# Performance work log

Measured on AMD Instinct MI355X. Metric: run time of the kernel, lower is better.

The kernel has to match this reference:

```python
"""Hybrid decoder trunk: DEPTH layers, each with four parallel token-mixer head groups and a SwiGLU FFN.

Every sub-layer uses sandwich RMSNorm. One combined input projection feeds all mixers:
  A  chunked causal spatial-gating MLP (gMLP)
  B  Conformer convolution module (causal)
  C  native sparse attention with compressed, selected and sliding-window branches
  D  multi-scale causal pooling mixer
The four outputs are concatenated into one output projection.

Input:  x (BATCH, SEQ, D_MODEL) float32.
Output: (BATCH, SEQ, D_MODEL).
"""
import jax, jax.numpy as jnp
from jax import lax
import numpy as np

D_MODEL = 1024
BATCH = 16
SEQ = 2048
DEPTH = 4

N_MIXERS = 4
GW = D_MODEL // N_MIXERS
HEAD_DIM = 64
SG_HEADS = GW // HEAD_DIM
SG_CHUNK = 128
CONV_WIDTH = 31
NSA_HEADS = GW // HEAD_DIM
CMP_BLOCK = 32
CMP_STRIDE = 16
SLC_BLOCK = 64
SLC_TOPK = 8
WIN = 512
Q_BLOCK = 128
FORCE_BONUS = 1e4
NEG = -1e30
POOL_WINDOWS = (2, 4, 8, 16)
POOL_GROUP = GW // len(POOL_WINDOWS)
FFN_HIDDEN = -(-8 * D_MODEL // (3 * 256)) * 256
RMS_EPS = 1e-6
LN_EPS = 1e-5
IN_SIZES = (GW, GW, GW, GW, GW, 6 * HEAD_DIM, 3 * NSA_HEADS, GW)
IN_COLS = sum(IN_SIZES)


def rmsnorm(x, g):
    xf = x.astype(jnp.float32)
    r = lax.rsqrt(jnp.mean(xf * xf, axis=-1, keepdims=True) + RMS_EPS)
    return (xf * r).astype(x.dtype) * g


def layernorm(x, g, b):
    xf = x.astype(jnp.float32)
    mu = jnp.mean(xf, axis=-1, keepdims=True)
    var = jnp.mean(jnp.square(xf - mu), axis=-1, keepdims=True)
    return ((xf - mu) * lax.rsqrt(var + LN_EPS)).astype(x.dtype) * g + b


def spatial_gating(u, v, ln_g, w_s, b_s):
    B, S, _ = u.shape
    nc = S // SG_CHUNK
    v = layernorm(v, ln_g, jnp.zeros((), v.dtype))
    v = v.reshape(B, nc, SG_CHUNK, SG_HEADS, HEAD_DIM)
    w = jnp.tril(w_s)
    sv = jnp.einsum('hts,bcshd->bcthd', w, v) + b_s.T[None, None, :, :, None]
    return u * sv.reshape(B, S, GW)


def conformer_conv(a, gate, w_dw, b_dw, ln_g, ln_b, w_pw, b_pw):
    h = a * jax.nn.sigmoid(gate)
    h = lax.conv_general_dilated(
        h, w_dw[:, None, :], window_strides=(1,), padding=[(CONV_WIDTH - 1, 0)],
        dimension_numbers=('NWC', 'WIO', 'NWC'), feature_group_count=GW) + b_dw
    h = jax.nn.silu(layernorm(h, ln_g, ln_b))
    return h @ w_pw + b_pw


def nsa_mixer(q, kv, gate_logits, pos_k, pos_v, w1k, w2k, w1v, w2v):
    B, S, _ = q.shape
    H, D = NSA_HEADS, HEAD_DIM
    dt = q.dtype
    q = q.reshape(B, S, H, D) * (D ** -0.5)
    k_c, v_c, k_s, v_s, k_w, v_w = jnp.split(kv, 6, axis=-1)
    pos = np.arange(S)

    n_cmp = (S - CMP_BLOCK) // CMP_STRIDE + 1
    blk_idx = np.arange(n_cmp)[:, None] * CMP_STRIDE + np.arange(CMP_BLOCK)[None, :]

    def compress(t, pe, w1, w2):
        tb = (t[:, blk_idx] + pe).reshape(B, n_cmp, CMP_BLOCK * D)
        return jax.nn.silu(tb @ w1) @ w2

    kc = compress(k_c, pos_k, w1k, w2k)
    vc = compress(v_c, pos_v, w1v, w2v)
    cmp_end = np.arange(n_cmp) * CMP_STRIDE + CMP_BLOCK - 1
    cmask = cmp_end[None, :] <= pos[:, None]
    has_cmp = cmask.any(axis=-1)[:, None]
    s = jnp.einsum('bshd,bcd->bhsc', q, kc).astype(jnp.float32)
    p_cmp = jnp.where(has_cmp, jax.nn.softmax(jnp.where(cmask, s, NEG), axis=-1), 0.0)
    o_cmp = jnp.einsum('bhsc,bcd->bshd', p_cmp.astype(dt), vc)

    n_slc = S // SLC_BLOCK
    c_start = np.arange(n_cmp) * CMP_STRIDE
    j_start = np.arange(n_slc) * SLC_BLOCK
    overlap = ((c_start[:, None] <= j_start[None, :] + SLC_BLOCK - 1)
               & (c_start[:, None] + CMP_BLOCK - 1 >= j_start[None, :])).astype(np.float32)
    imp = jnp.einsum('bhsc,cj->bsj', p_cmp, overlap)
    cur = pos // SLC_BLOCK
    jj = np.arange(n_slc)[None, :]
    valid_blk = j_start[None, :] <= pos[:, None]
    forced = (jj == 0) | (jj == cur[:, None]) | (jj == cur[:, None] - 1)
    score = jnp.where(valid_blk, imp + jnp.where(forced, FORCE_BONUS, 0.0), NEG)
    k_sel = min(SLC_TOPK, n_slc)
    top_val, top_idx = lax.top_k(score, k_sel)
    sel_ok = top_val > NEG / 2

    nb = S // Q_BLOCK
    qb = q.reshape(B, nb, Q_BLOCK, H, D).transpose(1, 0, 2, 3, 4)
    ib = top_idx.reshape(B, nb, Q_BLOCK, k_sel).transpose(1, 0, 2, 3)
    okb = sel_ok.reshape(B, nb, Q_BLOCK, k_sel).transpose(1, 0, 2, 3)
    qposb = jnp.arange(S).reshape(nb, Q_BLOCK)

    def sel_block(args):
        qc, ic, okc, qp = args
        tok = ic[..., None] * SLC_BLOCK + jnp.arange(SLC_BLOCK)
        kg = jax.vmap(lambda t, i: t[i])(k_s, tok)
        vg = jax.vmap(lambda t, i: t[i])(v_s, tok)
        m = okc[..., None] & (tok <= qp[None, :, None, None])
        sc = jnp.einsum('bqhd,bqkld->bhqkl', qc, kg).astype(jnp.float32)
        sc = jnp.where(m[:, None], sc, NEG).reshape(B, H, Q_BLOCK, k_sel * SLC_BLOCK)
        pr = jax.nn.softmax(sc, axis=-1).reshape(B, H, Q_BLOCK, k_sel, SLC_BLOCK)
        return jnp.einsum('bhqkl,bqkld->bqhd', pr.astype(dt), vg)

    o_slc = lax.map(sel_block, (qb, ib, okb, qposb))
    o_slc = o_slc.transpose(1, 0, 2, 3, 4).reshape(B, S, H, D)

    kpad = jnp.pad(k_w, ((0, 0), (WIN, 0), (0, 0)))
    vpad = jnp.pad(v_w, ((0, 0), (WIN, 0), (0, 0)))
    band = np.arange(nb)[:, None] * Q_BLOCK + np.arange(WIN + Q_BLOCK)[None, :]
    kb = kpad[:, band]
    vb = vpad[:, band]
    rel = np.arange(WIN + Q_BLOCK)[None, :] - WIN - np.arange(Q_BLOCK)[:, None]
    wmask = ((rel <= 0) & (rel > -WIN))[None] & ((band - WIN) >= 0)[:, None, :]
    qw = q.reshape(B, nb, Q_BLOCK, H, D)
    sw = jnp.einsum('bnqhd,bnkd->bhnqk', qw, kb).astype(jnp.float32)
    pw = jax.nn.softmax(jnp.where(wmask, sw, NEG), axis=-1)
    o_win = jnp.einsum('bhnqk,bnkd->bnqhd', pw.astype(dt), vb).reshape(B, S, H, D)

    g = jax.nn.sigmoid(gate_logits.reshape(B, S, H, 3))
    o = g[..., 0:1] * o_cmp + g[..., 1:2] * o_slc + g[..., 2:3] * o_win
    return o.reshape(B, S, GW)


def pool_mixer(xd, w_pool, scale):
    B, S, _ = xd.shape
    xf = xd.astype(jnp.float32)
    cs = jnp.pad(jnp.cumsum(xf, axis=1), ((0, 0), (1, 0), (0, 0)))
    t1 = np.arange(1, S + 1)
    outs = []
    for gi, w in enumerate(POOL_WINDOWS):
        sl = slice(gi * POOL_GROUP, (gi + 1) * POOL_GROUP)
        lo = np.maximum(t1 - w, 0)
        cnt = np.minimum(t1, w).astype(np.float32)
        mean = (cs[:, 1:, sl] - cs[:, lo, sl]) / cnt[None, :, None]
        outs.append((mean - xf[..., sl]).astype(xd.dtype) @ w_pool[gi])
    return jnp.concatenate(outs, axis=-1) * scale


def hybrid_layer(x, g_pre_mix, g_post_mix, g_pre_ffn, g_post_ffn, w_in,
                 sg_ln_g, sg_w, sg_b, cv_w, cv_b, cv_ln_g, cv_ln_b, cv_pw, cv_pw_b,
                 cmp_pos_k, cmp_pos_v, cmp_w1_k, cmp_w2_k, cmp_w1_v, cmp_w2_v,
                 pool_w, pool_scale, w_out, ffn_w_gu, ffn_w_down):
    h = rmsnorm(x, g_pre_mix)
    z = h @ w_in
    offs = [int(o) for o in np.cumsum(IN_SIZES)[:-1]]
    a_u, a_v, b_a, b_g, c_q, c_kv, c_gate, d_in = jnp.split(z, offs, axis=-1)
    y_a = spatial_gating(a_u, a_v, sg_ln_g, sg_w, sg_b)
    y_b = conformer_conv(b_a, b_g, cv_w, cv_b, cv_ln_g, cv_ln_b, cv_pw, cv_pw_b)
    y_c = nsa_mixer(c_q, c_kv, c_gate, cmp_pos_k, cmp_pos_v, cmp_w1_k, cmp_w2_k, cmp_w1_v, cmp_w2_v)
    y_d = pool_mixer(d_in, pool_w, pool_scale)
    mix = jnp.concatenate([y_a, y_b, y_c, y_d], axis=-1) @ w_out
    x = x + rmsnorm(mix, g_post_mix)
    h = rmsnorm(x, g_pre_ffn)
    gate, up = jnp.split(h @ ffn_w_gu, 2, axis=-1)
    f = (jax.nn.silu(gate) * up) @ ffn_w_down
    return x + rmsnorm(f, g_post_ffn)


def setup_inputs(seed: int = 0) -> dict:
    key = jax.random.key(seed)
    ks = jax.random.split(key, 32)
    f32 = jnp.float32

    def nrm(k, shape, scale):
        return jax.random.normal(k, shape, f32) * scale

    def gain(k, shape):
        return 1.0 + nrm(k, shape, 0.05)

    L = DEPTH
    return {
        'x': nrm(ks[0], (BATCH, SEQ, D_MODEL), 1.0),
        'g_pre_mix': gain(ks[1], (L, D_MODEL)),
        'g_post_mix': gain(ks[2], (L, D_MODEL)),
        'g_pre_ffn': gain(ks[3], (L, D_MODEL)),
        'g_post_ffn': gain(ks[4], (L, D_MODEL)),
        'w_in': nrm(ks[5], (L, D_MODEL, IN_COLS), D_MODEL ** -0.5),
        'sg_ln_g': gain(ks[6], (L, GW)),
        'sg_w': nrm(ks[7], (L, SG_HEADS, SG_CHUNK, SG_CHUNK), SG_CHUNK ** -0.5),
        'sg_b': 1.0 + nrm(ks[8], (L, SG_HEADS, SG_CHUNK), 0.01),
        'cv_w': nrm(ks[9], (L, CONV_WIDTH, GW), CONV_WIDTH ** -0.5),
        'cv_b': nrm(ks[10], (L, GW), 0.01),
        'cv_ln_g': gain(ks[11], (L, GW)),
        'cv_ln_b': nrm(ks[12], (L, GW), 0.01),
        'cv_pw': nrm(ks[13], (L, GW, GW), GW ** -0.5),
        'cv_pw_b': nrm(ks[14], (L, GW), 0.01),
        'cmp_pos_k': nrm(ks[15], (L, CMP_BLOCK, HEAD_DIM), 0.1),
        'cmp_pos_v': nrm(ks[16], (L, CMP_BLOCK, HEAD_DIM), 0.1),
        'cmp_w1_k': nrm(ks[17], (L, CMP_BLOCK * HEAD_DIM, HEAD_DIM), (CMP_BLOCK * HEAD_DIM) ** -0.5),
        'cmp_w2_k': nrm(ks[18], (L, HEAD_DIM, HEAD_DIM), HEAD_DIM ** -0.5),
        'cmp_w1_v': nrm(ks[19], (L, CMP_BLOCK * HEAD_DIM, HEAD_DIM), (CMP_BLOCK * HEAD_DIM) ** -0.5),
        'cmp_w2_v': nrm(ks[20], (L, HEAD_DIM, HEAD_DIM), HEAD_DIM ** -0.5),
        'pool_w': nrm(ks[21], (L, len(POOL_WINDOWS), POOL_GROUP, POOL_GROUP), POOL_GROUP ** -0.5),
        'pool_scale': gain(ks[22], (L, GW)),
        'w_out': nrm(ks[23], (L, D_MODEL, D_MODEL), D_MODEL ** -0.5),
        'ffn_w_gu': nrm(ks[24], (L, D_MODEL, 2 * FFN_HIDDEN), D_MODEL ** -0.5),
        'ffn_w_down': nrm(ks[25], (L, FFN_HIDDEN, D_MODEL), FFN_HIDDEN ** -0.5),
    }


def reference(x, g_pre_mix, g_post_mix, g_pre_ffn, g_post_ffn, w_in,
              sg_ln_g, sg_w, sg_b, cv_w, cv_b, cv_ln_g, cv_ln_b, cv_pw, cv_pw_b,
              cmp_pos_k, cmp_pos_v, cmp_w1_k, cmp_w2_k, cmp_w1_v, cmp_w2_v,
              pool_w, pool_scale, w_out, ffn_w_gu, ffn_w_down):
    for l in range(DEPTH):
        x = hybrid_layer(x, g_pre_mix[l], g_post_mix[l], g_pre_ffn[l], g_post_ffn[l], w_in[l],
                         sg_ln_g[l], sg_w[l], sg_b[l], cv_w[l], cv_b[l], cv_ln_g[l], cv_ln_b[l],
                         cv_pw[l], cv_pw_b[l], cmp_pos_k[l], cmp_pos_v[l], cmp_w1_k[l], cmp_w2_k[l],
                         cmp_w1_v[l], cmp_w2_v[l], pool_w[l], pool_scale[l], w_out[l],
                         ffn_w_gu[l], ffn_w_down[l])
    return x
```

## Files before the change

### kernel.hip

```cpp
#include <hip/hip_runtime.h>
#include <hip/hip_cooperative_groups.h>
#include <cstdio>
#include <cstdint>
namespace cg = cooperative_groups;
namespace pg8 {
#define PG8_LAS __attribute__((address_space(3)))
typedef unsigned short bf16_t;
typedef short bf16x8 __attribute__((ext_vector_type(8)));
typedef float f32x4 __attribute__((ext_vector_type(4)));
typedef unsigned u32x4 __attribute__((ext_vector_type(4)));
constexpr int BM = 256, BK = 64, HALF = 128, HTB = HALF * BK * 2  , STAGE_BYTES = 8 * HTB, NXCD = 8, WGM = 8;

__host__ __device__ __forceinline__ int lds_byte(int r, int c) { const int st = (r >> 4) * 2 + (c >> 5), rr = r & 15, cc = c & 31, ob = rr * 64 + cc * 2; return st * 1024 + (ob ^ (((ob >> 9) & 1) << 5)); }
__host__ __device__ __forceinline__ void stage_rc(int b, int& R, int& C) { const int st = b / 1024, sb = b % 1024, swz = sb ^ (((sb >> 9) & 1) << 5); R = (st >> 1) * 16 + swz / 64; C = (st & 1) * 32 + (swz % 64) / 2; }
__host__ __device__ __forceinline__ int perm32(int rho) { const int n = rho >> 4, i = rho & 15; return 8 * (i >> 2) + 4 * n + (i & 3); }

struct Unit { int pm, pn; };
struct Gemm { const bf16_t* A; const bf16_t* Bt; int M, N, K; };

struct StaticOrder {
    int nM, nN, nwg, G, c;
    __host__ __device__ void init(int M, int N, int G_, int c_) { nM = M / BM; nN = N / BM; nwg = nM * nN; G = G_; c = c_; }
    __host__ __device__ bool next(int i, Unit& u) const {
        const long L = (long)i * G + c; if (L >= nwg) return false;
// ... 63 lines not shown
        const int row0 = u.pm * BM + wr * 64 + fr, col0 = u.pn * HALF + wc * 32 + 8 * fq;
#pragma unroll
        for (int ai = 0; ai < 2; ++ai)
#pragma unroll
            for (int m = 0; m < 4; ++m) { bf16_t* rowp = O + (size_t)(row0 + ai * HALF + m * 16) * ldc + col0;
                const float r = rs[row0 + ai * HALF + m * 16];
                float h[8];
#pragma unroll
                for (int n = 0; n < 2; ++n)
#pragma unroll
                    for (int e = 0; e < 4; ++e) { const float g = acc[ai][0][m][n][e] * r, up = acc[ai][1][m][n][e] * r;
                        h[n * 4 + e] = g * __builtin_amdgcn_rcpf(1.0f + __builtin_amdgcn_exp2f(-1.4426950408889634f * g)) * up; }
                u32x4 w; w.x = cvt_pk_bf16(h[0], h[1]); w.y = cvt_pk_bf16(h[2], h[3]); w.z = cvt_pk_bf16(h[4], h[5]); w.w = cvt_pk_bf16(h[6], h[7]);
                *(u32x4*)rowp = w; }
    }
};
struct EpiBf16RS {
    static constexpr bool PERM = true, AFTER_DRAIN = false;
    bf16_t* O; int ldc; const float* rs;
    __device__ __forceinline__ void operator()(const f32x4 (&acc)[2][2][4][2], const Unit& u, int wr, int wc, int fr, int fq) const {
        const int row0 = u.pm * BM + wr * 64 + fr, col0 = u.pn * BM + wc * 32 + 8 * fq;
#pragma unroll
        for (int ai = 0; ai < 2; ++ai)
#pragma unroll
            for (int m = 0; m < 4; ++m) { bf16_t* rowp = O + (size_t)(row0 + ai * HALF + m * 16) * ldc + col0; const float r = rs[row0 + ai * HALF + m * 16];
#pragma unroll
                for (int bj = 0; bj < 2; ++bj) { const f32x4 v0 = acc[ai][bj][m][0] * r, v1 = acc[ai][bj][m][1] * r;
                    u32x4 w; w.x = cvt_pk_bf16(v0[0], v0[1]); w.y = cvt_pk_bf16(v0[2], v0[3]); w.z = cvt_pk_bf16(v1[0], v1[1]); w.w = cvt_pk_bf16(v1[2], v1[3]);
                    *(u32x4*)(rowp + bj * HALF) = w; } }
    }
};
template <class Epi, class Sched, bool ALIGN_EPI = false, bool SP2 = false>
__device__ __forceinline__ void gemm_phase(PG8_LAS unsigned char* lds, const Gemm g, const Sched& S, const Epi& E) {
    const int tid = threadIdx.x, wid = __builtin_amdgcn_readfirstlane(tid >> 6), lane = tid & 63, wr = wid >> 2, wc = wid & 3, fr = lane & 15, fq = lane >> 4;
    const int K = g.K, nt = K / BK;
    unsigned voffA[2], voffB[2];
#pragma unroll
    for (int i = 0; i < 2; ++i) { int R, C; stage_rc(tid * 16 + i * 8192, R, C); const int Rb = Epi::PERM ? ((R & ~31) + perm32(R & 31)) : R;
        voffA[i] = (unsigned)(R * K + C) * 2u; voffB[i] = (unsigned)(Rb * K + C) * 2u; }
    const size_t kstep = (size_t)(BK * 2);
    const size_t hstep = (size_t)HALF * K * 2;
    const size_t tstep = 2 * hstep;
    const unsigned ldsw = (unsigned)wid * 1024u;
    const int aoff = lds_byte(wr * 64 + fr, fq * 8), boff = lds_byte(wc * 32 + fr, fq * 8);
#define PG8_SA(b, h) (((b) * 2 + (h)) * HTB)
#define PG8_SB(b, h) ((4 + (b) * 2 + (h)) * HTB)
#define PG8_STAGE(bufoff, gbase, voff) do { _Pragma("unroll") for (int _i = 0; _i < 2; ++_i) \
        __builtin_amdgcn_global_load_lds((const unsigned*)((const char*)(gbase) + (voff)[_i]), (PG8_LAS unsigned*)(lds + (bufoff) + ldsw + _i * 8192), 16, 0, 0); } while (0)
#define PG8_LDA(dst, b, h) do { _Pragma("unroll") for (int m = 0; m < 4; ++m) _Pragma("unroll") for (int k = 0; k < 2; ++k) dst[m][k] = *(const PG8_LAS bf16x8*)(lds + PG8_SA(b, h) + aoff + m * 2048 + k * 1024); } while (0)
#define PG8_LDB(dst, b, h) do { _Pragma("unroll") for (int n = 0; n < 2; ++n) _Pragma("unroll") for (int k = 0; k < 2; ++k) dst[n][k] = *(const PG8_LAS bf16x8*)(lds + PG8_SB(b, h) + boff + n * 2048 + k * 1024); } while (0)
#define PG8_MMA(ai, bj, At, Bt) do { __builtin_amdgcn_s_setprio(1); _Pragma("unroll") for (int m = 0; m < 4; ++m) _Pragma("unroll") for (int n = 0; n < 2; ++n) _Pragma("unroll") for (int k = 0; k < 2; ++k) \
        acc[ai][bj][m][n] = __builtin_amdgcn_mfma_f32_16x16x32_bf16(Bt[n][k], At[m][k], acc[ai][bj][m][n], 0, 0, 0); __builtin_amdgcn_s_setprio(0); } while (0)
#define PG8_WAIT_V(n) asm volatile("s_waitcnt vmcnt(" #n ")" ::: "memory")
#define PG8_WAIT_L(n) asm volatile("s_waitcnt lgkmcnt(" #n ")" ::: "memory")
#define PG8_BAR __builtin_amdgcn_s_barrier()
#define PG8_SCHED __builtin_amdgcn_sched_barrier(0)
    Unit cur, nxt; int ui = 0;
    if (!S.next(0, cur)) return;
    f32x4 acc[2][2][4][2];
#pragma unroll
    for (int a = 0; a < 2; ++a)
#pragma unroll
        for (int b = 0; b < 2; ++b)
#pragma unroll
            for (int m = 0; m < 4; ++m)
#pragma unroll
                for (int n = 0; n < 2; ++n) acc[a][b][m][n] = (f32x4){0.f, 0.f, 0.f, 0.f};
// ... 540 lines not shown
    __builtin_amdgcn_sched_barrier(0);
    if (HA && ma) {
#pragma unroll
        for (int nt = 0; nt < 4; ++nt)
#pragma unroll
            for (int rg = 0; rg < 4; ++rg) s[nt][rg] = okA(16 * nt + 4 * q + rg) ? s[nt][rg] : -1e30f; }
    if (HB && mb) {
#pragma unroll
        for (int nt = 0; nt < 4; ++nt)
#pragma unroll
            for (int rg = 0; rg < 4; ++rg) s[4 + nt][rg] = okB(16 * nt + 4 * q + rg) ? s[4 + nt][rg] : -1e30f; }
    float mx = m_run;
#pragma unroll
    for (int nt = N0; nt < N1; ++nt)
#pragma unroll
        for (int rg = 0; rg < 4; ++rg) mx = fmaxf(mx, s[nt][rg]);
    mx = fmaxf(mx, __shfl_xor(mx, 16)); mx = fmaxf(mx, __shfl_xor(mx, 32));
    if (__ballot(mx != m_run) != 0ull) {
        const float sc = __builtin_amdgcn_exp2f(m_run - mx); m_run = mx; o5 = o5 * sc;
#pragma unroll
        for (int dt = 0; dt < 4; ++dt) o[dt] = o[dt] * sc; }
#pragma unroll
    for (int nt = N0; nt < N1; ++nt)
#pragma unroll
        for (int rg = 0; rg < 4; ++rg) s[nt][rg] = __builtin_amdgcn_exp2f(s[nt][rg] - mx);
    const unsigned onesw = (fr == 0) ? 0x3f803f80u : 0u; const v4u vones = (v4u){onesw, onesw, onesw, onesw};
#pragma unroll
    for (int k2 = K0; k2 < K1; ++k2) { v4u pf; pf.x = pk2(s[2 * k2][0], s[2 * k2][1]); pf.y = pk2(s[2 * k2][2], s[2 * k2][3]); pf.z = pk2(s[2 * k2 + 1][0], s[2 * k2 + 1][1]); pf.w = pk2(s[2 * k2 + 1][2], s[2 * k2 + 1][3]);
        o5 = mfma16(vones, pf, o5);
#pragma unroll
        for (int dt = 0; dt < 4; ++dt) { v4u vf; vf.x = vfa[k2][dt].x; vf.y = vfa[k2][dt].y; vf.z = vfb[k2][dt].x; vf.w = vfb[k2][dt].y; o[dt] = mfma16(vf, pf, o[dt]); } }
}

__device__ __forceinline__ void nsa_attn(ArgP A, int l, int item, LAS unsigned char* lds, int tid, int wave, int lane, int dry = 0) {
    const bf16* Z = (const bf16*)(A->ws + WS_Z); bf16* MIX = (bf16*)(A->ws + WS_MIX);
    const bf16* VTS = (const bf16*)(A->ws + WS_VTS); const bf16* VTW = (const bf16*)(A->ws + WS_VTW);
    const bf16* KC = (const bf16*)(A->ws + WS_KC); const bf16* VCT = (const bf16*)(A->ws + WS_VCT);
    const int jq = item >> 8, ib = item & 255, b = 2 * (ib & 7) + ((ib >> 3) & 1), a = ib >> 4;
    const int tau = (jq == 0) ? a : (jq == 1) ? 31 - a : (jq == 2) ? 32 + a : 63 - a;
    const int t0 = 32 * tau;
    LAS bf16* TB = (LAS bf16*)lds;
    LAS bf16* KT = TB; LAS bf16* VT = TB + 9216;
    LAS float* PS = (LAS float*)(lds + 71680) + wave * (16 * 132);
    LAS float* IMP = (LAS float*)(lds + 139264) + wave * 128;
    LAS unsigned* WANY = (LAS unsigned*)(lds + 143360);
    const int fr = lane & 15, q = lane >> 4, tt = fr >> 2, hh = fr & 3;
    const int t = t0 + 4 * wave + tt; const size_t grow = (size_t)b * SEQ + t;
    const int skey = tid >> 3, spc = tid & 7;
    const int curb = t0 >> 6, wlo = (t0 >= 511) ? ((t0 - 511) >> 6) : 0;
    const bf16* kbase = Z + ((size_t)b * SEQ + skey) * ZC + 8 * spc;
    const size_t vbase = ((size_t)b * 64 + skey) * SEQ + 8 * spc;
    const v4u zero4 = (v4u){0u, 0u, 0u, 0u};
    v4u kr[2], vr[2];
    kr[0] = *(const v4u*)(kbase + ZC_KS); vr[0] = *(const v4u*)(VTS + vbase);
    if (curb > 0) { kr[1] = *(const v4u*)(kbase + (size_t)(64 * curb) * ZC + ZC_KS); vr[1] = *(const v4u*)(VTS + vbase + 64 * curb); } else { kr[1] = zero4; vr[1] = zero4; }
    v4u qf[2];
#pragma unroll
    for (int ks = 0; ks < 2; ++ks) { const v4u w = *(const v4u*)(Z + grow * ZC + ZC_Q + 64 * hh + 32 * ks + 8 * q);
        const float qs = 0.125f * 1.4426950408889634f;
        qf[ks].x = pk2(bflo(w.x) * qs, bfhi(w.x) * qs); qf[ks].y = pk2(bflo(w.y) * qs, bfhi(w.y) * qs);
        qf[ks].z = pk2(bflo(w.z) * qs, bfhi(w.z) * qs); qf[ks].w = pk2(bflo(w.w) * qs, bfhi(w.w) * qs); }
    const float g0 = sigmoidf_(bf2f(Z[grow * ZC + ZC_G + 3 * hh + 0])), g1 = sigmoidf_(bf2f(Z[grow * ZC + ZC_G + 3 * hh + 1])), g2 = sigmoidf_(bf2f(Z[grow * ZC + ZC_G + 3 * hh + 2]));
#pragma unroll
    for (int x = 0; x < 2; ++x) { const int pi = tid + 512 * x;
        { const int c = pi >> 3, pc = pi & 7; *(LAS v4u*)(KT + c * 72 + 8 * pc) = *(const v4u*)(KC + ((size_t)b * 128 + c) * 64 + 8 * pc); }
        { const int c = pi >> 3, pc = pi & 7; const v4u w = *(const v4u*)(VCT + ((size_t)b * 128 + c) * 64 + 8 * pc); LAS bf16* vp = VT + (8 * pc) * 136 + c;
            vp[0] = (bf16)(w.x & 0xffffu); vp[136] = (bf16)(w.x >> 16); vp[272] = (bf16)(w.y & 0xffffu); vp[408] = (bf16)(w.y >> 16);
            vp[544] = (bf16)(w.z & 0xffffu); vp[680] = (bf16)(w.z >> 16); vp[816] = (bf16)(w.w & 0xffffu); vp[952] = (bf16)(w.w >> 16); } }
    __syncthreads();
    f32x4 facc[4];
    unsigned long long bal0, bal1;
    {
        f32x4 s[8];
#pragma unroll
        for (int nt = 0; nt < 8; ++nt) { const v4u k0 = *(const LAS v4u*)(KT + (16 * nt + fr) * 72 + 8 * q), k1 = *(const LAS v4u*)(KT + (16 * nt + fr) * 72 + 32 + 8 * q);
            s[nt] = mfma16(k0, qf[0], (f32x4){0.f, 0.f, 0.f, 0.f}); s[nt] = mfma16(k1, qf[1], s[nt]); }
        float mx = -1e30f;
#pragma unroll
        for (int nt = 0; nt < 8; ++nt)
#pragma unroll
            for (int rg = 0; rg < 4; ++rg) { const int c = 16 * nt + 4 * q + rg; const float v = (16 * c + 31 <= t) ? s[nt][rg] : -1e30f; s[nt][rg] = v; mx = fmaxf(mx, v); }
        mx = fmaxf(mx, __shfl_xor(mx, 16)); mx = fmaxf(mx, __shfl_xor(mx, 32));
        float sum = 0.f;
#pragma unroll
        for (int nt = 0; nt < 8; ++nt)
#pragma unroll
            for (int rg = 0; rg < 4; ++rg) { const float p = (s[nt][rg] > -5e29f) ? __builtin_amdgcn_exp2f(s[nt][rg] - mx) : 0.f; s[nt][rg] = p; sum += p; }
        sum += __shfl_xor(sum, 16); sum += __shfl_xor(sum, 32);
        const float inv = (t >= 31) ? 1.0f / sum : 0.f;
#pragma unroll
        for (int nt = 0; nt < 8; ++nt) { s[nt] = s[nt] * inv; *(LAS f32x4*)(PS + fr * 132 + 16 * nt + 4 * q) = s[nt]; }
        f32x4 oc[4];
#pragma unroll
        for (int dt = 0; dt < 4; ++dt) oc[dt] = (f32x4){0.f, 0.f, 0.f, 0.f};
#pragma unroll
        for (int k2 = 0; k2 < 4; ++k2) { v4u pf; pf.x = pk2(s[2 * k2][0], s[2 * k2][1]); pf.y = pk2(s[2 * k2][2], s[2 * k2][3]); pf.z = pk2(s[2 * k2 + 1][0], s[2 * k2 + 1][1]); pf.w = pk2(s[2 * k2 + 1][2], s[2 * k2 + 1][3]);
#pragma unroll
            for (int dt = 0; dt < 4; ++dt) { const v2u va = *(const LAS v2u*)(VT + (16 * dt + fr) * 136 + 32 * k2 + 4 * q), vb = *(const LAS v2u*)(VT + (16 * dt + fr) * 136 + 32 * k2 + 16 + 4 * q);
                v4u vf; vf.x = va.x; vf.y = va.y; vf.z = vb.x; vf.w = vb.y; oc[dt] = mfma16(vf, pf, oc[dt]); } }
#pragma unroll
        for (int dt = 0; dt < 4; ++dt) facc[dt] = oc[dt] * g0;
        LDS_WAIT();
        const int tt2 = lane >> 4, jl = lane & 15, t2 = t0 + 4 * wave + tt2, cur = t2 >> 6;
        float key[2];
#pragma unroll
        for (int x = 0; x < 2; ++x) { const int j = jl + 16 * x; float im = 0.f;
#pragma unroll
            for (int i = 0; i < 5; ++i) { const int c = 4 * j - 1 + i;
                if (c >= 0 && c <= 126) { im += PS[(4 * tt2 + 0) * 132 + c]; im += PS[(4 * tt2 + 1) * 132 + c]; im += PS[(4 * tt2 + 2) * 132 + c]; im += PS[(4 * tt2 + 3) * 132 + c]; } }
            const bool valid = j <= cur, forced = (j == 0) | (j == cur) | (j == cur - 1);
            key[x] = valid ? (forced ? im + 1e4f : im) : -1e30f; IMP[tt2 * 32 + j] = key[x]; }
        LDS_WAIT();
        int rk0 = 0, rk1 = 0;
        f32x4 kq[8];
#pragma unroll
        for (int i = 0; i < 8; ++i) kq[i] = *(const LAS f32x4*)(IMP + tt2 * 32 + 4 * i);
#pragma unroll
        for (int j2 = 0; j2 < 32; ++j2) { const float k2 = kq[j2 >> 2][j2 & 3];
            rk0 += ((k2 > key[0]) || (k2 == key[0] && j2 < jl)) ? 1 : 0; rk1 += ((k2 > key[1]) || (k2 == key[1] && j2 < jl + 16)) ? 1 : 0; }
        const bool sel0 = (jl <= cur) && rk0 < 8, sel1 = (jl + 16 <= cur) && rk1 < 8;
        bal0 = __ballot(sel0); bal1 = __ballot(sel1);
    }
    const unsigned msk = (unsigned)((bal0 >> (16 * tt)) & 0xffffull) | ((unsigned)((bal1 >> (16 * tt)) & 0xffffull) << 16);
    unsigned wany = 0;
#pragma unroll
    for (int x = 0; x < 4; ++x) wany |= (unsigned)((bal0 >> (16 * x)) & 0xffffull) | ((unsigned)((bal1 >> (16 * x)) & 0xffffull) << 16);
    if (lane == 0) WANY[wave] = wany;
#define ATT_PUT(buf) do { LAS bf16* Kn_ = TB + (buf) * 17920; LAS bf16* Vn_ = Kn_ + 9216; \
        *(LAS v4u*)(Kn_ + skey * 72 + 8 * spc) = kr[0]; *(LAS v4u*)(Kn_ + (64 + skey) * 72 + 8 * spc) = kr[1]; \
        *(LAS v4u*)(Vn_ + skey * 136 + 8 * spc) = vr[0]; *(LAS v4u*)(Vn_ + skey * 136 + 64 + 8 * spc) = vr[1]; } while (0)
    ATT_PUT(1);
    __syncthreads();
    unsigned uni = 0;
#pragma unroll
    for (int w = 0; w < 8; ++w) uni |= WANY[w];
    if (dry & 2) return;
    unsigned rem = uni & ~1u & ~(1u << curb); int gph = 0, gj = wlo;
    int cph = 0, cja = 0, cjb = (curb > 0) ? curb : -1, tb = 1;
    int nph, nja, njb;
#define ATT_NEXT() do { if (gph == 0 && rem == 0u) gph = 1; \
        if (gph == 0) { nph = 0; nja = __builtin_ctz(rem); rem &= rem - 1u; if (rem) { njb = __builtin_ctz(rem); rem &= rem - 1u; } else njb = -1; } \
        else if (gph == 1 && gj <= curb) { nph = 1; nja = gj++; if (gj <= curb) njb = gj++; else njb = -1; } \
        else { gph = 2; nph = 2; nja = 0; njb = -1; } } while (0)
    ATT_NEXT();
    float m_run = -1e4f; f32x4 o5 = (f32x4){0.f, 0.f, 0.f, 0.f}; f32x4 o[4];
#pragma unroll
    for (int dt = 0; dt < 4; ++dt) o[dt] = (f32x4){0.f, 0.f, 0.f, 0.f};
    while (cph != 2) {
        if (nph != 2) { const int kc = nph ? ZC_KW : ZC_KS; const bf16* vsrc = nph ? VTW : VTS;
            kr[0] = *(const v4u*)(kbase + (size_t)(64 * nja) * ZC + kc); vr[0] = *(const v4u*)(vsrc + vbase + 64 * nja);
            if (njb >= 0) { kr[1] = *(const v4u*)(kbase + (size_t)(64 * njb) * ZC + kc); vr[1] = *(const v4u*)(vsrc + vbase + 64 * njb); } else { kr[1] = zero4; vr[1] = zero4; } }
        const LAS bf16* Kb = TB + tb * 17920; const LAS bf16* Vb = Kb + 9216; const int ka = 64 * cja, kb2 = 64 * cjb;
        {
            const bool selA = (msk >> cja) & 1u, selB = (cjb >= 0) && ((msk >> cjb) & 1u);
            const bool ua = cph ? true : ((wany >> cja) & 1u), ub = (cjb >= 0) && (cph ? true : ((wany >> cjb) & 1u));
            if ((ua || ub) && !(dry & 1)) { const float rba = (cph || selA) ? 0.f : -1e30f, rbb = (cph || selB) ? 0.f : -1e30f; const int tlo = cph ? t - 512 : -(1 << 30);
                const bool ma = (cja == curb) || (cph && cja <= wlo + 1), mb = (cjb == curb) || (cph && cjb <= wlo + 1);
                auto okA = [=](int kk) { const int kp = ka + kk; return (kp <= t) && (kp > tlo); }; auto okB = [=](int kk) { const int kp = kb2 + kk; return (kp <= t) && (kp > tlo); };
                if (ua && ub) attn_pair<1, 1>(Kb, Vb, qf, fr, q, m_run, o5, o, rba, rbb, ma, mb, okA, okB);
                else if (ua) attn_pair<1, 0>(Kb, Vb, qf, fr, q, m_run, o5, o, rba, rbb, ma, mb, okA, okB);
                else attn_pair<0, 1>(Kb, Vb, qf, fr, q, m_run, o5, o, rba, rbb, ma, mb, okA, okB); } }
        if (nph != 2) ATT_PUT(tb ^ 1);
        if (cph == 0 && nph != 0) {
            const float lt = __shfl(o5[0], fr); const float sc = g1 / lt;
#pragma unroll
            for (int dt = 0; dt < 4; ++dt) { facc[dt] = facc[dt] + o[dt] * sc; o[dt] = (f32x4){0.f, 0.f, 0.f, 0.f}; }
            m_run = -1e4f; o5 = (f32x4){0.f, 0.f, 0.f, 0.f}; }
        __syncthreads();
        cph = nph; cja = nja; cjb = njb; tb ^= 1; ATT_NEXT();
    }
#undef ATT_NEXT
#undef ATT_PUT
    { const float lt = __shfl(o5[0], fr); const float sc = g2 / lt;
#pragma unroll
        for (int dt = 0; dt < 4; ++dt) facc[dt] = facc[dt] + o[dt] * sc; }
    if (!dry) {
#pragma unroll
    for (int dt = 0; dt < 4; ++dt) { v2u w; w.x = pk2(facc[dt].x, facc[dt].y); w.y = pk2(facc[dt].z, facc[dt].w);
        *(v2u*)(MIX + grow * DM + 512 + 64 * hh + 16 * dt + 4 * q) = w; } }
}

#define XB_TMO      128
#define XB_XCNT(j)  (256  + 64 * (j))
#define XB_XSUB(j)  (1280 + 64 * (j))
#define XB_XGEN(j)  (2304 + 64 * (j))
#define XB_TOP      3328
#define XB_TOPGEN   3392
#define XCD_BAR_WORDS 3456
#define XB_SPIN_CAP (1u << 18)

__device__ __forceinline__ unsigned xb_ld(unsigned* p)              { return __hip_atomic_load(p, __ATOMIC_RELAXED, __HIP_MEMORY_SCOPE_AGENT); }
__device__ __forceinline__ unsigned xb_add(unsigned* p, unsigned v) { return __hip_atomic_fetch_add(p, v, __ATOMIC_RELAXED, __HIP_MEMORY_SCOPE_AGENT); }
__device__ __forceinline__ unsigned xb_xcc_id() { return (unsigned)__builtin_amdgcn_s_getreg((3 << 11) | 20) & 0xFu; }
#define XB_SPIN(cond, bar) do { unsigned _sp = 0; while (cond) { __builtin_amdgcn_s_sleep(1); \
    if ((++_sp & 255u) == 0u) { if (xb_ld(&(bar)[XB_TMO])) break; if (_sp > XB_SPIN_CAP) { atomicAdd(&(bar)[XB_TMO], 1u); break; } } } } while (0)

struct XcdBarrier {
    unsigned* bar; unsigned x;
    volatile LAS unsigned* st;
};

__device__ __forceinline__ XcdBarrier xcd_barrier_post(unsigned* bar, volatile LAS unsigned* st) {
    XcdBarrier b; b.bar = bar; b.x = xb_xcc_id(); b.st = st;
    if (threadIdx.x == 0) (void)xb_add(&bar[XB_XCNT(b.x)], 1u);
    return b;
}
__device__ __forceinline__ void xcd_barrier_complete(unsigned* bar, unsigned x, unsigned& nloc, unsigned& nx) {
    const unsigned G = gridDim.x * gridDim.y * gridDim.z;
    unsigned sum, cnt, mine, sp = 0u;
    for (;;) {
        sum = 0u; cnt = 0u; mine = 0u;
#pragma unroll
        for (unsigned j = 0; j < 16; ++j) { const unsigned c = xb_ld(&bar[XB_XCNT(j)]); sum += c; cnt += (c > 0u) ? 1u : 0u; mine = (j == x) ? c : mine; }
// ... 96 lines not shown
        if (st == 0) {
#if PHSEL & 2
            pg8::Gemm g{H, (const bf16*)(wl + WO_IN), MROWS, ZC, DM}; pg8::StaticOrder S; S.init(MROWS, ZC, G, bid);
            pg8::EpiBf16RS E{Zb, ZC, R2 + (size_t)(2 * l) * MROWS};
            pg8::gemm_phase<pg8::EpiBf16RS, pg8::StaticOrder, PG8_ALIGN, PG8_SP2>(lds, g, S, E);
#endif
        } else if (st == 1) {
#if PHSEL & 4
            for (int it0 = bid; it0 < 1536 + (ITREP ? 512 : 0); it0 += G) {
                int it = it0; int tid_i = tid; ArgP A_i = A; asm volatile("" : "+v"(tid_i), "+s"(A_i));
                const int lane_i = tid_i & 63, wave_i = __builtin_amdgcn_readfirstlane(tid_i >> 6);
                if (it0 >= 1536) { const int e = it0 - 1536; if (ITREP == 1) { if (e >= 256) continue; it = e; } else if (ITREP == 2) it = 256 + e; else if (ITREP == 4) it = 768 + e; else { if (e >= 256) continue; it = 1280 + e; } }
                if (it < 256) {
#if PHSEL & 256
                    mixer_a(A_i, l, it, lds, tid_i, wave_i, lane_i);
#endif
                } else if (it < 768) {
#if PHSEL & 512
                    mixer_b(A_i, l, it - 256, lds, tid_i, wave_i, lane_i);
#endif
                } else if (it < 1280) {
#if PHSEL & 1024
                    mixer_d(A_i, l, it - 768, lds, tid_i, wave_i, lane_i);
#endif
                } else {
#if PHSEL & 2048
                    nsa_compress(A_i, l, it - 1280, lds, tid_i, wave_i, lane_i);
#endif
                }
            }
#endif
        } else if (st == 2) {
#if PHSEL & 8
            for (int it0 = bid; it0 < 1024 + (ATDRY ? 1024 : 0); it0 += G) { const int it = it0 & 1023; const int dry_ = (it0 >= 1024) ? ATDRY : 0; int tid_i = tid; ArgP A_i = A; asm volatile("" : "+v"(tid_i), "+s"(A_i));
                nsa_attn(A_i, l, it, lds, tid_i, __builtin_amdgcn_readfirstlane(tid_i >> 6), tid_i & 63, dry_); }
#endif
        } else if (st == 3 || st == 6) {
#if PHSEL & 16
            pg8::Gemm g{st == 3 ? MIX : HID, (const bf16*)(wl + (st == 3 ? WO_OUT : WO_DN)), MROWS, DM, st == 3 ? DM : FFH}; pg8::StaticOrder S; S.init(MROWS, DM, G, bid);
            pg8::EpiBf16<0> E{Y, DM, nullptr, 0, 0, 1.f};
            pg8::gemm_phase<pg8::EpiBf16<0>, pg8::StaticOrder, PG8_ALIGN, PG8_SP2>(lds, g, S, E);
#endif
        } else if (st == 4) {
#if PHSEL & 32
#if (REPMASK >> 4) & 1
            norm_bf<false>(H, HID, Y, A->in[I_GQM] + l * DM, (float*)(ws + WS_MIX), nullptr, bid, G, wave, lane);
#endif
            norm_bf<false>(H, H, Y, A->in[I_GQM] + l * DM, R2 + (size_t)(2 * l + 1) * MROWS, nullptr, bid, G, wave, lane);
#endif
        } else if (st == 5) {
#if PHSEL & 64
            pg8::Gemm g{H, (const bf16*)(wl + WO_GU), MROWS, 2 * FFH, DM}; pg8::StaticOrder S; S.init(MROWS, 2 * FFH, G, bid);
            pg8::EpiSwiGLU E{HID, FFH, R2 + (size_t)(2 * l + 1) * MROWS};
            pg8::gemm_phase<pg8::EpiSwiGLU, pg8::StaticOrder, PG8_ALIGN, PG8_SP2>(lds, g, S, E);
#endif
        } else {
#if PHSEL & 128
            const bool last = (l == DEPTH - 1);
#if (REPMASK >> 7) & 1
            norm_bf<false>(H, HID, Y, A->in[I_GQF] + l * DM, (float*)(ws + WS_MIX), nullptr, bid, G, wave, lane);
#endif
            if (last) norm_bf<true>(H, H, Y, A->in[I_GQF] + l * DM, nullptr, A->out, bid, G, wave, lane);
            else norm_bf<false>(H, H, Y, A->in[I_GQF] + l * DM, R2 + (size_t)(2 * l + 2) * MROWS, nullptr, bid, G, wave, lane);
#endif
        }
    }
}

// ... 30 lines not shown
```

Before: 4.551 ms.

## Process 64 query rows per NSA attention item, sharing each K/V tile

The NSA attention work item now covers 64 query positions instead of 32, with each wave handling two groups of four tokens. Each staged 64-key K/V tile is reused for both groups through a new attn_tile2 helper. The item count is halved from 1024 to 512, and the block-selection pair scheduling is replaced by a single-block-per-step walk over the union of selected blocks followed by the sliding window. This removes the dry-run debug path. The intent is to halve K/V staging and synchronisation per query, at the cost of more registers per wave and fewer items to balance across workgroups.

```diff
diff --git a/kernel.hip b/kernel.hip
--- a/kernel.hip
+++ b/kernel.hip
@@ -119,7 +119,8 @@
 };
 template <class Epi, class Sched, bool ALIGN_EPI = false, bool SP2 = false>
 __device__ __forceinline__ void gemm_phase(PG8_LAS unsigned char* lds, const Gemm g, const Sched& S, const Epi& E) {
-    const int tid = threadIdx.x, wid = __builtin_amdgcn_readfirstlane(tid >> 6), lane = tid & 63, wr = wid >> 2, wc = wid & 3, fr = lane & 15, fq = lane >> 4;
+    int tid_l = threadIdx.x; asm volatile("" : "+v"(tid_l));
+    const int tid = tid_l, wid = __builtin_amdgcn_readfirstlane(tid >> 6), lane = tid & 63, wr = wid >> 2, wc = wid & 3, fr = lane & 15, fq = lane >> 4;
     const int K = g.K, nt = K / BK;
     unsigned voffA[2], voffB[2];
 #pragma unroll
@@ -726,35 +727,82 @@
         for (int dt = 0; dt < 4; ++dt) { v4u vf; vf.x = vfa[k2][dt].x; vf.y = vfa[k2][dt].y; vf.z = vfb[k2][dt].x; vf.w = vfb[k2][dt].y; o[dt] = mfma16(vf, pf, o[dt]); } }
 }
 
-__device__ __forceinline__ void nsa_attn(ArgP A, int l, int item, LAS unsigned char* lds, int tid, int wave, int lane, int dry = 0) {
-    const bf16* Z = (const bf16*)(A->ws + WS_Z); bf16* MIX = (bf16*)(A->ws + WS_MIX);
-    const bf16* VTS = (const bf16*)(A->ws + WS_VTS); const bf16* VTW = (const bf16*)(A->ws + WS_VTW);
-    const bf16* KC = (const bf16*)(A->ws + WS_KC); const bf16* VCT = (const bf16*)(A->ws + WS_VCT);
+template <class MaskF>
+__device__ __forceinline__ void attn_tile2(const LAS bf16* KT, const LAS bf16* VT, const v4u (&qf)[2][2], int fr, int q, float (&m_run)[2], f32x4 (&o5)[2], f32x4 (&o)[2][4],
+                                           const bool (&need)[2], const float (&rb)[2], bool masked, MaskF okf) {
+    v4u kf0[4], kf1[4];
+#pragma unroll
+    for (int nt = 0; nt < 4; ++nt) { kf0[nt] = *(const LAS v4u*)(KT + (16 * nt + fr) * 72 + 8 * q); kf1[nt] = *(const LAS v4u*)(KT + (16 * nt + fr) * 72 + 32 + 8 * q); }
+    __builtin_amdgcn_sched_barrier(0);
+    f32x4 s[2][4];
+#pragma unroll
+    for (int g = 0; g < 2; ++g) if (need[g]) {
+#pragma unroll
+        for (int nt = 0; nt < 4; ++nt) { s[g][nt] = mfma16(kf0[nt], qf[g][0], (f32x4){rb[g], rb[g], rb[g], rb[g]}); s[g][nt] = mfma16(kf1[nt], qf[g][1], s[g][nt]); } }
+    __builtin_amdgcn_sched_barrier(0);
+    v2u vfa[2][4], vfb[2][4];
+#pragma unroll
+    for (int k2 = 0; k2 < 2; ++k2)
+#pragma unroll
+        for (int dt = 0; dt < 4; ++dt) { vfa[k2][dt] = *(const LAS v2u*)(VT + (16 * dt + fr) * 72 + 32 * k2 + 4 * q); vfb[k2][dt] = *(const LAS v2u*)(VT + (16 * dt + fr) * 72 + 32 * k2 + 16 + 4 * q); }
+    __builtin_amdgcn_sched_barrier(0);
+    const unsigned onesw = (fr == 0) ? 0x3f803f80u : 0u; const v4u vones = (v4u){onesw, onesw, onesw, onesw};
+#pragma unroll
+    for (int g = 0; g < 2; ++g) if (need[g]) {
+        if (masked) {
+#pragma unroll
+            for (int nt = 0; nt < 4; ++nt)
+#pragma unroll
+                for (int rg = 0; rg < 4; ++rg) s[g][nt][rg] = okf(g, 16 * nt + 4 * q + rg) ? s[g][nt][rg] : -1e30f; }
+        float mx = m_run[g];
+#pragma unroll
+        for (int nt = 0; nt < 4; ++nt)
+#pragma unroll
+            for (int rg = 0; rg < 4; ++rg) mx = fmaxf(mx, s[g][nt][rg]);
+        mx = fmaxf(mx, __shfl_xor(mx, 16)); mx = fmaxf(mx, __shfl_xor(mx, 32));
+        if (__ballot(mx != m_run[g]) != 0ull) { const float sc = __builtin_amdgcn_exp2f(m_run[g] - mx); m_run[g] = mx; o5[g] = o5[g] * sc;
+#pragma unroll
+            for (int dt = 0; dt < 4; ++dt) o[g][dt] = o[g][dt] * sc; }
+#pragma unroll
+        for (int nt = 0; nt < 4; ++nt)
+#pragma unroll
+            for (int rg = 0; rg < 4; ++rg) s[g][nt][rg] = __builtin_amdgcn_exp2f(s[g][nt][rg] - mx);
+#pragma unroll
+        for (int k2 = 0; k2 < 2; ++k2) { v4u pf; pf.x = pk2(s[g][2 * k2][0], s[g][2 * k2][1]); pf.y = pk2(s[g][2 * k2][2], s[g][2 * k2][3]); pf.z = pk2(s[g][2 * k2 + 1][0], s[g][2 * k2 + 1][1]); pf.w = pk2(s[g][2 * k2 + 1][2], s[g][2 * k2 + 1][3]);
+            o5[g] = mfma16(vones, pf, o5[g]);
+#pragma unroll
+            for (int dt = 0; dt < 4; ++dt) { v4u vf; vf.x = vfa[k2][dt].x; vf.y = vfa[k2][dt].y; vf.z = vfb[k2][dt].x; vf.w = vfb[k2][dt].y; o[g][dt] = mfma16(vf, pf, o[g][dt]); } } }
+}
+
+__device__ __forceinline__ void nsa_attn(ArgP A, int l, int item, LAS unsigned char* lds, int tid, int wave, int lane) {
+#define Z ((const bf16*)(A->ws + WS_Z))
+#define MIX ((bf16*)(A->ws + WS_MIX))
+#define VTS ((const bf16*)(A->ws + WS_VTS))
+#define VTW ((const bf16*)(A->ws + WS_VTW))
+#define KC ((const bf16*)(A->ws + WS_KC))
+#define VCT ((const bf16*)(A->ws + WS_VCT))
     const int jq = item >> 8, ib = item & 255, b = 2 * (ib & 7) + ((ib >> 3) & 1), a = ib >> 4;
-    const int tau = (jq == 0) ? a : (jq == 1) ? 31 - a : (jq == 2) ? 32 + a : 63 - a;
-    const int t0 = 32 * tau;
-    LAS bf16* TB = (LAS bf16*)lds;
-    LAS bf16* KT = TB; LAS bf16* VT = TB + 9216;
-    LAS float* PS = (LAS float*)(lds + 71680) + wave * (16 * 132);
-    LAS float* IMP = (LAS float*)(lds + 139264) + wave * 128;
-    LAS unsigned* WANY = (LAS unsigned*)(lds + 143360);
+    const int tau = jq ? 31 - a : a;
+    const int t0 = 64 * tau, curb = tau, wlo = (tau >= 8) ? tau - 8 : 0;
+    LAS bf16* KT = (LAS bf16*)lds; LAS bf16* VT = KT + 9216;
+    LAS bf16* TB = (LAS bf16*)(lds + 35840);
+    LAS float* PS = (LAS float*)(lds + 72704) + wave * (16 * 132);
+    LAS float* IMP = (LAS float*)(lds + 140288) + wave * 128;
+    LAS unsigned* WANY = (LAS unsigned*)(lds + 144384);
     const int fr = lane & 15, q = lane >> 4, tt = fr >> 2, hh = fr & 3;
-    const int t = t0 + 4 * wave + tt; const size_t grow = (size_t)b * SEQ + t;
     const int skey = tid >> 3, spc = tid & 7;
-    const int curb = t0 >> 6, wlo = (t0 >= 511) ? ((t0 - 511) >> 6) : 0;
     const bf16* kbase = Z + ((size_t)b * SEQ + skey) * ZC + 8 * spc;
     const size_t vbase = ((size_t)b * 64 + skey) * SEQ + 8 * spc;
-    const v4u zero4 = (v4u){0u, 0u, 0u, 0u};
-    v4u kr[2], vr[2];
-    kr[0] = *(const v4u*)(kbase + ZC_KS); vr[0] = *(const v4u*)(VTS + vbase);
-    if (curb > 0) { kr[1] = *(const v4u*)(kbase + (size_t)(64 * curb) * ZC + ZC_KS); vr[1] = *(const v4u*)(VTS + vbase + 64 * curb); } else { kr[1] = zero4; vr[1] = zero4; }
-    v4u qf[2];
-#pragma unroll
-    for (int ks = 0; ks < 2; ++ks) { const v4u w = *(const v4u*)(Z + grow * ZC + ZC_Q + 64 * hh + 32 * ks + 8 * q);
-        const float qs = 0.125f * 1.4426950408889634f;
-        qf[ks].x = pk2(bflo(w.x) * qs, bfhi(w.x) * qs); qf[ks].y = pk2(bflo(w.y) * qs, bfhi(w.y) * qs);
-        qf[ks].z = pk2(bflo(w.z) * qs, bfhi(w.z) * qs); qf[ks].w = pk2(bflo(w.w) * qs, bfhi(w.w) * qs); }
-    const float g0 = sigmoidf_(bf2f(Z[grow * ZC + ZC_G + 3 * hh + 0])), g1 = sigmoidf_(bf2f(Z[grow * ZC + ZC_G + 3 * hh + 1])), g2 = sigmoidf_(bf2f(Z[grow * ZC + ZC_G + 3 * hh + 2]));
+    v4u kr = *(const v4u*)(kbase + ZC_KS), vr = *(const v4u*)(VTS + vbase);
+    int tq[2]; size_t grow[2]; v4u qf[2][2]; float g0[2], g1[2], g2[2];
+#pragma unroll
+    for (int g = 0; g < 2; ++g) { tq[g] = t0 + 8 * wave + 4 * g + tt; grow[g] = (size_t)b * SEQ + tq[g];
+#pragma unroll
+        for (int ks = 0; ks < 2; ++ks) { const v4u w = *(const v4u*)(Z + grow[g] * ZC + ZC_Q + 64 * hh + 32 * ks + 8 * q);
+            const float qs = 0.125f * 1.4426950408889634f;
+            qf[g][ks].x = pk2(bflo(w.x) * qs, bfhi(w.x) * qs); qf[g][ks].y = pk2(bflo(w.y) * qs, bfhi(w.y) * qs);
+            qf[g][ks].z = pk2(bflo(w.z) * qs, bfhi(w.z) * qs); qf[g][ks].w = pk2(bflo(w.w) * qs, bfhi(w.w) * qs); }
+        g0[g] = sigmoidf_(bf2f(Z[grow[g] * ZC + ZC_G + 3 * hh + 0])); g1[g] = sigmoidf_(bf2f(Z[grow[g] * ZC + ZC_G + 3 * hh + 1])); g2[g] = sigmoidf_(bf2f(Z[grow[g] * ZC + ZC_G + 3 * hh + 2])); }
 #pragma unroll
     for (int x = 0; x < 2; ++x) { const int pi = tid + 512 * x;
         { const int c = pi >> 3, pc = pi & 7; *(LAS v4u*)(KT + c * 72 + 8 * pc) = *(const v4u*)(KC + ((size_t)b * 128 + c) * 64 + 8 * pc); }
@@ -762,13 +810,16 @@
             vp[0] = (bf16)(w.x & 0xffffu); vp[136] = (bf16)(w.x >> 16); vp[272] = (bf16)(w.y & 0xffffu); vp[408] = (bf16)(w.y >> 16);
             vp[544] = (bf16)(w.z & 0xffffu); vp[680] = (bf16)(w.z >> 16); vp[816] = (bf16)(w.w & 0xffffu); vp[952] = (bf16)(w.w >> 16); } }
     __syncthreads();
-    f32x4 facc[4];
-    unsigned long long bal0, bal1;
-    {
+    f32x4 facc[2][4];
+    unsigned msk[2], wny[2];
+#pragma unroll 1
+    for (int g = 0; g < 2; ++g) {
+        const int t = t0 + 8 * wave + 4 * g + tt;
+        const v4u q0 = g ? qf[1][0] : qf[0][0], q1 = g ? qf[1][1] : qf[0][1];
         f32x4 s[8];
 #pragma unroll
         for (int nt = 0; nt < 8; ++nt) { const v4u k0 = *(const LAS v4u*)(KT + (16 * nt + fr) * 72 + 8 * q), k1 = *(const LAS v4u*)(KT + (16 * nt + fr) * 72 + 32 + 8 * q);
-            s[nt] = mfma16(k0, qf[0], (f32x4){0.f, 0.f, 0.f, 0.f}); s[nt] = mfma16(k1, qf[1], s[nt]); }
+            s[nt] = mfma16(k0, q0, (f32x4){0.f, 0.f, 0.f, 0.f}); s[nt] = mfma16(k1, q1, s[nt]); }
         float mx = -1e30f;
 #pragma unroll
         for (int nt = 0; nt < 8; ++nt)
@@ -792,10 +843,11 @@
 #pragma unroll
             for (int dt = 0; dt < 4; ++dt) { const v2u va = *(const LAS v2u*)(VT + (16 * dt + fr) * 136 + 32 * k2 + 4 * q), vb = *(const LAS v2u*)(VT + (16 * dt + fr) * 136 + 32 * k2 + 16 + 4 * q);
                 v4u vf; vf.x = va.x; vf.y = va.y; vf.z = vb.x; vf.w = vb.y; oc[dt] = mfma16(vf, pf, oc[dt]); } }
-#pragma unroll
-        for (int dt = 0; dt < 4; ++dt) facc[dt] = oc[dt] * g0;
+        const float gg = g ? g0[1] : g0[0];
+#pragma unroll
+        for (int dt = 0; dt < 4; ++dt) { const f32x4 v = oc[dt] * gg; if (g) facc[1][dt] = v; else facc[0][dt] = v; }
         LDS_WAIT();
-        const int tt2 = lane >> 4, jl = lane & 15, t2 = t0 + 4 * wave + tt2, cur = t2 >> 6;
+        const int tt2 = lane >> 4, jl = lane & 15, t2 = t0 + 8 * wave + 4 * g + tt2, cur = t2 >> 6;
         float key[2];
 #pragma unroll
         for (int x = 0; x < 2; ++x) { const int j = jl + 16 * x; float im = 0.f;
@@ -813,66 +865,59 @@
         for (int j2 = 0; j2 < 32; ++j2) { const float k2 = kq[j2 >> 2][j2 & 3];
             rk0 += ((k2 > key[0]) || (k2 == key[0] && j2 < jl)) ? 1 : 0; rk1 += ((k2 > key[1]) || (k2 == key[1] && j2 < jl + 16)) ? 1 : 0; }
         const bool sel0 = (jl <= cur) && rk0 < 8, sel1 = (jl + 16 <= cur) && rk1 < 8;
-        bal0 = __ballot(sel0); bal1 = __ballot(sel1);
-    }
-    const unsigned msk = (unsigned)((bal0 >> (16 * tt)) & 0xffffull) | ((unsigned)((bal1 >> (16 * tt)) & 0xffffull) << 16);
-    unsigned wany = 0;
-#pragma unroll
-    for (int x = 0; x < 4; ++x) wany |= (unsigned)((bal0 >> (16 * x)) & 0xffffull) | ((unsigned)((bal1 >> (16 * x)) & 0xffffull) << 16);
-    if (lane == 0) WANY[wave] = wany;
-#define ATT_PUT(buf) do { LAS bf16* Kn_ = TB + (buf) * 17920; LAS bf16* Vn_ = Kn_ + 9216; \
-        *(LAS v4u*)(Kn_ + skey * 72 + 8 * spc) = kr[0]; *(LAS v4u*)(Kn_ + (64 + skey) * 72 + 8 * spc) = kr[1]; \
-        *(LAS v4u*)(Vn_ + skey * 136 + 8 * spc) = vr[0]; *(LAS v4u*)(Vn_ + skey * 136 + 64 + 8 * spc) = vr[1]; } while (0)
-    ATT_PUT(1);
+        const unsigned long long bal0 = __ballot(sel0), bal1 = __ballot(sel1);
+        const unsigned mk = (unsigned)((bal0 >> (16 * tt)) & 0xffffull) | ((unsigned)((bal1 >> (16 * tt)) & 0xffffull) << 16);
+        unsigned wa = 0;
+#pragma unroll
+        for (int x = 0; x < 4; ++x) wa |= (unsigned)((bal0 >> (16 * x)) & 0xffffull) | ((unsigned)((bal1 >> (16 * x)) & 0xffffull) << 16);
+        if (g) { msk[1] = mk; wny[1] = wa; } else { msk[0] = mk; wny[0] = wa; }
+        LDS_WAIT();
+    }
+    if (lane == 0) WANY[wave] = wny[0] | wny[1];
+    *(LAS v4u*)(TB + skey * 72 + 8 * spc) = kr; *(LAS v4u*)(TB + 4608 + skey * 72 + 8 * spc) = vr;
     __syncthreads();
     unsigned uni = 0;
 #pragma unroll
     for (int w = 0; w < 8; ++w) uni |= WANY[w];
-    if (dry & 2) return;
-    unsigned rem = uni & ~1u & ~(1u << curb); int gph = 0, gj = wlo;
-    int cph = 0, cja = 0, cjb = (curb > 0) ? curb : -1, tb = 1;
-    int nph, nja, njb;
-#define ATT_NEXT() do { if (gph == 0 && rem == 0u) gph = 1; \
-        if (gph == 0) { nph = 0; nja = __builtin_ctz(rem); rem &= rem - 1u; if (rem) { njb = __builtin_ctz(rem); rem &= rem - 1u; } else njb = -1; } \
-        else if (gph == 1 && gj <= curb) { nph = 1; nja = gj++; if (gj <= curb) njb = gj++; else njb = -1; } \
-        else { gph = 2; nph = 2; nja = 0; njb = -1; } } while (0)
-    ATT_NEXT();
-    float m_run = -1e4f; f32x4 o5 = (f32x4){0.f, 0.f, 0.f, 0.f}; f32x4 o[4];
-#pragma unroll
-    for (int dt = 0; dt < 4; ++dt) o[dt] = (f32x4){0.f, 0.f, 0.f, 0.f};
+    int cph = 0, cj = 0, nph = 0, nj = 0, tb = 0;
+#define ATT_ADV(ph, j) do { if (ph == 0) { const unsigned rem = uni & ~((2u << j) - 1u); if (rem) j = __builtin_ctz(rem); else { ph = 1; j = wlo; } } else if (++j > curb) ph = 2; } while (0)
+    ATT_ADV(nph, nj);
+    float m_run[2] = {-1e4f, -1e4f}; f32x4 o5[2], o[2][4];
+#pragma unroll
+    for (int g = 0; g < 2; ++g) { o5[g] = (f32x4){0.f, 0.f, 0.f, 0.f};
+#pragma unroll
+        for (int dt = 0; dt < 4; ++dt) o[g][dt] = (f32x4){0.f, 0.f, 0.f, 0.f}; }
     while (cph != 2) {
-        if (nph != 2) { const int kc = nph ? ZC_KW : ZC_KS; const bf16* vsrc = nph ? VTW : VTS;
-            kr[0] = *(const v4u*)(kbase + (size_t)(64 * nja) * ZC + kc); vr[0] = *(const v4u*)(vsrc + vbase + 64 * nja);
-            if (njb >= 0) { kr[1] = *(const v4u*)(kbase + (size_t)(64 * njb) * ZC + kc); vr[1] = *(const v4u*)(vsrc + vbase + 64 * njb); } else { kr[1] = zero4; vr[1] = zero4; } }
-        const LAS bf16* Kb = TB + tb * 17920; const LAS bf16* Vb = Kb + 9216; const int ka = 64 * cja, kb2 = 64 * cjb;
-        {
-            const bool selA = (msk >> cja) & 1u, selB = (cjb >= 0) && ((msk >> cjb) & 1u);
-            const bool ua = cph ? true : ((wany >> cja) & 1u), ub = (cjb >= 0) && (cph ? true : ((wany >> cjb) & 1u));
-            if ((ua || ub) && !(dry & 1)) { const float rba = (cph || selA) ? 0.f : -1e30f, rbb = (cph || selB) ? 0.f : -1e30f; const int tlo = cph ? t - 512 : -(1 << 30);
-                const bool ma = (cja == curb) || (cph && cja <= wlo + 1), mb = (cjb == curb) || (cph && cjb <= wlo + 1);
-                auto okA = [=](int kk) { const int kp = ka + kk; return (kp <= t) && (kp > tlo); }; auto okB = [=](int kk) { const int kp = kb2 + kk; return (kp <= t) && (kp > tlo); };
-                if (ua && ub) attn_pair<1, 1>(Kb, Vb, qf, fr, q, m_run, o5, o, rba, rbb, ma, mb, okA, okB);
-                else if (ua) attn_pair<1, 0>(Kb, Vb, qf, fr, q, m_run, o5, o, rba, rbb, ma, mb, okA, okB);
-                else attn_pair<0, 1>(Kb, Vb, qf, fr, q, m_run, o5, o, rba, rbb, ma, mb, okA, okB); } }
-        if (nph != 2) ATT_PUT(tb ^ 1);
-        if (cph == 0 && nph != 0) {
-            const float lt = __shfl(o5[0], fr); const float sc = g1 / lt;
-#pragma unroll
-            for (int dt = 0; dt < 4; ++dt) { facc[dt] = facc[dt] + o[dt] * sc; o[dt] = (f32x4){0.f, 0.f, 0.f, 0.f}; }
-            m_run = -1e4f; o5 = (f32x4){0.f, 0.f, 0.f, 0.f}; }
+        if (nph != 2) { kr = *(const v4u*)(kbase + (size_t)(64 * nj) * ZC + (nph ? ZC_KW : ZC_KS)); vr = *(const v4u*)((nph ? VTW : VTS) + vbase + 64 * nj); }
+        { const LAS bf16* Kb = TB + tb * 9216; const LAS bf16* Vb = Kb + 4608; const int kb = 64 * cj;
+            const bool need[2] = { cph ? true : (bool)((wny[0] >> cj) & 1u), cph ? true : (bool)((wny[1] >> cj) & 1u) };
+            if (need[0] || need[1]) { const float rb[2] = { (cph || ((msk[0] >> cj) & 1u)) ? 0.f : -1e30f, (cph || ((msk[1] >> cj) & 1u)) ? 0.f : -1e30f };
+                const int tA = tq[0], tB = tq[1], wl = cph ? 512 : (1 << 30);
+                attn_tile2(Kb, Vb, qf, fr, q, m_run, o5, o, need, rb, (cj == curb) || (cph && cj <= wlo),
+                           [=](int g, int kk) { const int kp = kb + kk, tg = g ? tB : tA; return (kp <= tg) && (kp > tg - wl); }); } }
+        if (nph != 2) { LAS bf16* Kn = TB + (tb ^ 1) * 9216; *(LAS v4u*)(Kn + skey * 72 + 8 * spc) = kr; *(LAS v4u*)(Kn + 4608 + skey * 72 + 8 * spc) = vr; }
+        if (cph == 0 && nph == 1) {
+#pragma unroll
+            for (int g = 0; g < 2; ++g) { const float lt = __shfl(o5[g][0], fr); const float sc = g1[g] / lt;
+#pragma unroll
+                for (int dt = 0; dt < 4; ++dt) { facc[g][dt] = facc[g][dt] + o[g][dt] * sc; o[g][dt] = (f32x4){0.f, 0.f, 0.f, 0.f}; }
+                m_run[g] = -1e4f; o5[g] = (f32x4){0.f, 0.f, 0.f, 0.f}; } }
         __syncthreads();
-        cph = nph; cja = nja; cjb = njb; tb ^= 1; ATT_NEXT();
-    }
-#undef ATT_NEXT
-#undef ATT_PUT
-    { const float lt = __shfl(o5[0], fr); const float sc = g2 / lt;
-#pragma unroll
-        for (int dt = 0; dt < 4; ++dt) facc[dt] = facc[dt] + o[dt] * sc; }
-    if (!dry) {
-#pragma unroll
-    for (int dt = 0; dt < 4; ++dt) { v2u w; w.x = pk2(facc[dt].x, facc[dt].y); w.y = pk2(facc[dt].z, facc[dt].w);
-        *(v2u*)(MIX + grow * DM + 512 + 64 * hh + 16 * dt + 4 * q) = w; } }
-}
+        cph = nph; cj = nj; tb ^= 1; ATT_ADV(nph, nj);
+    }
+#undef ATT_ADV
+#pragma unroll
+    for (int g = 0; g < 2; ++g) { const float lt = __shfl(o5[g][0], fr); const float sc = g2[g] / lt;
+#pragma unroll
+        for (int dt = 0; dt < 4; ++dt) { const f32x4 v = facc[g][dt] + o[g][dt] * sc; v2u w; w.x = pk2(v.x, v.y); w.y = pk2(v.z, v.w);
+            *(v2u*)(MIX + grow[g] * DM + 512 + 64 * hh + 16 * dt + 4 * q) = w; } }
+}
+#undef Z
+#undef MIX
+#undef VTS
+#undef VTW
+#undef KC
+#undef VCT
 
 #define XB_TMO      128
 #define XB_XCNT(j)  (256  + 64 * (j))
@@ -1035,8 +1080,8 @@
 #endif
         } else if (st == 2) {
 #if PHSEL & 8
-            for (int it0 = bid; it0 < 1024 + (ATDRY ? 1024 : 0); it0 += G) { const int it = it0 & 1023; const int dry_ = (it0 >= 1024) ? ATDRY : 0; int tid_i = tid; ArgP A_i = A; asm volatile("" : "+v"(tid_i), "+s"(A_i));
-                nsa_attn(A_i, l, it, lds, tid_i, __builtin_amdgcn_readfirstlane(tid_i >> 6), tid_i & 63, dry_); }
+            for (int it = bid; it < 512; it += G) { int tid_i = tid; ArgP A_i = A; asm volatile("" : "+v"(tid_i), "+s"(A_i));
+                nsa_attn(A_i, l, it, lds, tid_i, __builtin_amdgcn_readfirstlane(tid_i >> 6), tid_i & 63); }
 #endif
         } else if (st == 3 || st == 6) {
 #if PHSEL & 16
```

After: 4.436 ms. 1.03x faster.
